# Performance work log

Measured on AMD Instinct MI355X. Metric: run time of the kernel, lower is better.

Reference implementation:

```python
"""Two layers of a hybrid diffusion / flow-matching backbone over latent tokens.

Each layer (weights shared between the context prefix and the latent tokens):
  1. macaron half-step SwiGLU FFN (residual weight 1/2), adaLN-modulated
  2. parallel head-group token mixing from ONE combined input projection:
       - 12 heads of 2-D neighbourhood attention (min(8,ROWS) x 16 clamped window,
         learned per-head 2-D relative position bias, QK-norm); latent queries see
         their window keys plus all context keys in one softmax; context queries
         see all context keys
       - 4 channel groups of FNet Fourier mixing (real part of the 2-D DFT over
         (positions, group channels)), followed by a per-group linear map
     outputs concatenated over head groups into ONE output projection
  3. macaron half-step SwiGLU FFN (residual weight 1/2), adaLN-modulated
Latent tokens are modulated by c, context tokens by the learned vector c_ctx.

Inputs:  x (BATCH, SEQ, D_MODEL), c (BATCH, D_MODEL), ctx (BATCH, CTX_LEN, D_MODEL),
         c_ctx (D_MODEL,), per-layer weights stacked on a leading DEPTH axis.
Output:  latent stream (BATCH, SEQ, D_MODEL).
"""
import jax, jax.numpy as jnp
from jax import lax

D_MODEL = 2048
BATCH = 4
SEQ = 2048
DEPTH = 2

CTX_LEN = 256
GRID_W = 64
HEAD_DIM = 128
D_MIX = D_MODEL
N_NA_HEADS = 12
NA_WIDTH = N_NA_HEADS * HEAD_DIM
N_FOUR_GROUPS = 4
FOUR_DIM = 128
FOUR_WIDTH = N_FOUR_GROUPS * FOUR_DIM
IN_WIDTH = 3 * NA_WIDTH + FOUR_WIDTH
WIN_ROWS = 8
WIN_COLS = 16
D_FF = 5632
N_MOD = 9
EPS = 1e-6


def _rms(x, w):
    xf = x.astype(jnp.float32)
    y = xf * lax.rsqrt(jnp.mean(xf * xf, axis=-1, keepdims=True) + EPS)
    return (y * w.astype(jnp.float32)).astype(x.dtype)


def _modulate(xn, shift, scale):
    return xn * (1 + scale) + shift


def _swiglu(h, wi, wo):
    g, u = jnp.split(h @ wi, 2, axis=-1)
    return (jax.nn.silu(g) * u) @ wo


def _heads(t, gain=None):
    B, L, _ = t.shape
    t = t.reshape(B, L, N_NA_HEADS, HEAD_DIM)
    return t if gain is None else _rms(t, gain)


def _fourier(f, w_four):
    B, L, _ = f.shape
    fg = f.reshape(B, L, N_FOUR_GROUPS, FOUR_DIM).transpose(0, 2, 1, 3).astype(jnp.float32)
    mixed = jnp.fft.fft2(fg, axes=(-2, -1), norm="ortho").real.astype(f.dtype)
    out = jnp.einsum('bglc,gcd->blgd', mixed, w_four)
    return out.reshape(B, L, FOUR_WIDTH)


def _ctx_attn(qc, kc, vc):
    B, L, H, Dh = qc.shape
    s = jnp.einsum('bqhd,bkhd->bhqk', qc, kc).astype(jnp.float32) * (Dh ** -0.5)
    p = jax.nn.softmax(s, axis=-1).astype(vc.dtype)
    return jnp.einsum('bhqk,bkhd->bqhd', p, vc).reshape(B, L, H * Dh)


def _na_latent(q, k, v, kc, vc, rpb, rows):
    B, N, H, Dh = q.shape
    kh = min(WIN_ROWS, rows)
    kw = WIN_COLS

    def grid(t):
        return t.reshape(B, rows, GRID_W, H, Dh).transpose(0, 3, 1, 2, 4)

    qg, kg, vg = grid(q), grid(k), grid(v)
    r = jnp.arange(rows)
    row_start = jnp.clip(r - kh // 2, 0, rows - kh)
    row_idx = row_start[:, None] + jnp.arange(kh)
    k_rows = jnp.take(kg, row_idx, axis=2)
    v_rows = jnp.take(vg, row_idx, axis=2)

    col = jnp.arange(GRID_W)
    col_start = jnp.clip(col - kw // 2, 0, GRID_W - kw)
    col_in = (col[None, :] >= col_start[:, None]) & (col[None, :] < col_start[:, None] + kw)
    dr = row_idx - r[:, None] + (WIN_ROWS - 1)
    dc = jnp.clip(col[None, :] - col[:, None], -(kw - 1), kw - 1) + (WIN_COLS - 1)
    bias = rpb[:, dr[:, None, :, None], dc[None, :, None, :]]

    scale = Dh ** -0.5
    s_win = jnp.einsum('bhrqd,bhrikd->bhrqik', qg, k_rows).astype(jnp.float32) * scale \
        + bias.astype(jnp.float32)
    s_win = jnp.where(col_in[:, None, :], s_win, -jnp.inf)
    s_ctx = jnp.einsum('bhrqd,bchd->bhrqc', qg, kc).astype(jnp.float32) * scale
    s = jnp.concatenate([s_win.reshape(B, H, rows, GRID_W, kh * GRID_W), s_ctx], axis=-1)
    p = jax.nn.softmax(s, axis=-1).astype(v.dtype)
    p_win = p[..., :kh * GRID_W].reshape(B, H, rows, GRID_W, kh, GRID_W)
    p_ctx = p[..., kh * GRID_W:]
    o = jnp.einsum('bhrqik,bhrikd->bhrqd', p_win, v_rows) \
        + jnp.einsum('bhrqc,bchd->bhrqd', p_ctx, vc)
    return o.transpose(0, 2, 3, 1, 4).reshape(B, N, H * Dh)


def setup_inputs(seed: int = 0) -> dict:
    key = jax.random.key(seed)
    ks = jax.random.split(key, 17)

    def nrm(k, shape, s):
        return jax.random.normal(k, shape, jnp.float32) * s

    return {
        "x": nrm(ks[0], (BATCH, SEQ, D_MODEL), 1.0),
        "c": nrm(ks[1], (BATCH, D_MODEL), 1.0),
        "ctx": nrm(ks[2], (BATCH, CTX_LEN, D_MODEL), 1.0),
        "c_ctx": nrm(ks[3], (D_MODEL,), 1.0),
        "w_mod": nrm(ks[4], (DEPTH, D_MODEL, N_MOD * D_MODEL), 0.5 * D_MODEL ** -0.5),
        "b_mod": nrm(ks[5], (DEPTH, N_MOD * D_MODEL), 0.02),
        "norm_w": 1.0 + nrm(ks[6], (DEPTH, 3, D_MODEL), 0.1),
        "ffn1_wi": nrm(ks[7], (DEPTH, D_MODEL, 2 * D_FF), D_MODEL ** -0.5),
        "ffn1_wo": nrm(ks[8], (DEPTH, D_FF, D_MODEL), D_FF ** -0.5),
        "w_in": nrm(ks[9], (DEPTH, D_MODEL, IN_WIDTH), D_MODEL ** -0.5),
        "q_norm_w": 1.0 + nrm(ks[10], (DEPTH, HEAD_DIM), 0.1),
        "k_norm_w": 1.0 + nrm(ks[11], (DEPTH, HEAD_DIM), 0.1),
        "rpb": nrm(ks[12], (DEPTH, N_NA_HEADS, 2 * WIN_ROWS - 1, 2 * WIN_COLS - 1), 0.5),
        "w_four": nrm(ks[13], (DEPTH, N_FOUR_GROUPS, FOUR_DIM, FOUR_DIM), FOUR_DIM ** -0.5),
        "w_out": nrm(ks[14], (DEPTH, D_MIX, D_MODEL), D_MIX ** -0.5),
        "ffn2_wi": nrm(ks[15], (DEPTH, D_MODEL, 2 * D_FF), D_MODEL ** -0.5),
        "ffn2_wo": nrm(ks[16], (DEPTH, D_FF, D_MODEL), D_FF ** -0.5),
    }


def reference(x, c, ctx, c_ctx, w_mod, b_mod, norm_w, ffn1_wi, ffn1_wo, w_in,
              q_norm_w, k_norm_w, rpb, w_four, w_out, ffn2_wi, ffn2_wo):
    B, N, D = x.shape
    rows = N // GRID_W
    xc = ctx
    for l in range(DEPTH):
        last = l == DEPTH - 1
        m = [t[:, None, :] for t in jnp.split(jax.nn.silu(c) @ w_mod[l] + b_mod[l], N_MOD, axis=-1)]
        mc = jnp.split(jax.nn.silu(c_ctx) @ w_mod[l] + b_mod[l], N_MOD, axis=-1)

        x = x + 0.5 * m[2] * _swiglu(_modulate(_rms(x, norm_w[l, 0]), m[0], m[1]), ffn1_wi[l], ffn1_wo[l])
        xc = xc + 0.5 * mc[2] * _swiglu(_modulate(_rms(xc, norm_w[l, 0]), mc[0], mc[1]), ffn1_wi[l], ffn1_wo[l])

        h = _modulate(_rms(x, norm_w[l, 1]), m[3], m[4]) @ w_in[l]
        q, k, v, f = jnp.split(h, [NA_WIDTH, 2 * NA_WIDTH, 3 * NA_WIDTH], axis=-1)
        hcn = _modulate(_rms(xc, norm_w[l, 1]), mc[3], mc[4])
        if last:
            kc, vc = jnp.split(hcn @ w_in[l][:, NA_WIDTH:3 * NA_WIDTH], 2, axis=-1)
        else:
            qc, kc, vc, fc = jnp.split(hcn @ w_in[l], [NA_WIDTH, 2 * NA_WIDTH, 3 * NA_WIDTH], axis=-1)
        kc_h = _heads(kc, k_norm_w[l])
        vc_h = _heads(vc)

        na = _na_latent(_heads(q, q_norm_w[l]), _heads(k, k_norm_w[l]), _heads(v), kc_h, vc_h, rpb[l], rows)
        y = jnp.concatenate([na, _fourier(f, w_four[l])], axis=-1) @ w_out[l]
        x = x + m[5] * y

        if not last:
            nac = _ctx_attn(_heads(qc, q_norm_w[l]), kc_h, vc_h)
            yc = jnp.concatenate([nac, _fourier(fc, w_four[l])], axis=-1) @ w_out[l]
            xc = xc + mc[5] * yc
            xc = xc + 0.5 * mc[8] * _swiglu(_modulate(_rms(xc, norm_w[l, 2]), mc[6], mc[7]), ffn2_wi[l], ffn2_wo[l])

        x = x + 0.5 * m[8] * _swiglu(_modulate(_rms(x, norm_w[l, 2]), m[6], m[7]), ffn2_wi[l], ffn2_wo[l])
    return x
```

## Files before the change

kernel.hip:

```cpp
#include <hip/hip_runtime.h>
#include <hip/hip_cooperative_groups.h>
#include <cstdio>
namespace cg = cooperative_groups;

#define LAS __attribute__((address_space(3)))
typedef unsigned short bf16_t;
typedef short bf16x8 __attribute__((ext_vector_type(8)));
typedef float f32x4 __attribute__((ext_vector_type(4)));
typedef float f32x2 __attribute__((ext_vector_type(2)));
typedef unsigned u32x4 __attribute__((ext_vector_type(4)));
typedef unsigned u32x2 __attribute__((ext_vector_type(2)));

#ifndef MULTI_LAUNCH
#define MULTI_LAUNCH 0
#endif
#ifndef REP_PH
#define REP_PH (-1)
#endif
#ifndef REP_N
#define REP_N 0
#endif
#define ATT_REP 1
#define DFT_REP 1
#define SYNC_REP 1
#define NORM_REP 1

constexpr int D = 2048, TL = 8192, TC = 1024, T = TL + TC, FF = 5632, NMODC = 9 * 2048;
constexpr int NTHR = 512;
constexpr int LDS_STAGE = 131072;
constexpr int LDS_BYTES = LDS_STAGE + 64;
constexpr float LOG2E = 1.4426950408889634f;

constexpr size_t SZ_MOD = (size_t)2 * 5 * NMODC * 4;
constexpr size_t OFF_BAR = 0;
constexpr size_t SZ_BAR = 16384;
constexpr size_t OFF_MOD = OFF_BAR + SZ_BAR;
constexpr size_t OFF_WCS = OFF_MOD + SZ_MOD;
constexpr size_t OFF_X = OFF_WCS + (size_t)2 * 4 * 2 * 128 * 128 * 4;
constexpr size_t OFF_A = OFF_X + (size_t)T * D * 4;
constexpr size_t OFF_H = OFF_A + (size_t)T * D * 2;
constexpr size_t OFF_QK = OFF_H + (size_t)T * FF * 2;
constexpr size_t OFF_VTL = OFF_QK + (size_t)T * 3072 * 2;
constexpr size_t OFF_VTC = OFF_VTL + (size_t)4 * 1536 * 2048 * 2;
constexpr size_t OFF_UTL = OFF_VTC + (size_t)4 * 1536 * 256 * 2;
constexpr size_t OFF_UTC = OFF_UTL + (size_t)2048 * 4096 * 2;
constexpr size_t OFF_CAT = OFF_UTC + (size_t)2048 * 512 * 2;
constexpr size_t OFF_DFTL = OFF_CAT + (size_t)T * D * 2;
constexpr size_t OFF_DFTC = OFF_DFTL + (size_t)2048 * 4096 * 2;
constexpr size_t OFF_W = OFF_DFTC + (size_t)256 * 512 * 2;
constexpr size_t WSZ_WI = (size_t)2 * FF * D * 2, WSZ_WO = (size_t)D * FF * 2, WSZ_QK = (size_t)3072 * D * 2, WSZ_VF = (size_t)2560 * D * 2, WSZ_OUT = (size_t)D * D * 2;
constexpr size_t WO_WI1 = 0, WO_WO1 = WO_WI1 + WSZ_WI, WO_QK = WO_WO1 + WSZ_WO, WO_VF = WO_QK + WSZ_QK, WO_OUT = WO_VF + WSZ_VF, WO_WI2 = WO_OUT + WSZ_OUT, WO_WO2 = WO_WI2 + WSZ_WI;
constexpr size_t WSZ_LAYER = WO_WO2 + WSZ_WO;
constexpr size_t OFF_PART = OFF_W + 2 * WSZ_LAYER;
constexpr size_t OFF_DUMMY = OFF_PART + (size_t)8 * 32 * 65536 * 4;
constexpr size_t WS_END = OFF_DUMMY + (size_t)T * D * 4;

struct Params {
    const float* x; const float* c; const float* ctx; const float* c_ctx; const float* w_mod; const float* b_mod; const float* norm_w;
    const float* ffn1_wi; const float* ffn1_wo; const float* w_in; const float* q_norm_w; const float* k_norm_w; const float* rpb; const float* w_four;
    const float* w_out; const float* ffn2_wi; const float* ffn2_wo;
    float* out; unsigned char* ws; int ph_lo, ph_hi;
};

typedef const __attribute__((address_space(4))) Params* PP;

__device__ __forceinline__ unsigned pk_bf16(float lo, float hi) { unsigned r; asm("v_cvt_pk_bf16_f32 %0, %1, %2" : "=v"(r) : "v"(lo), "v"(hi)); return r; }
__device__ __forceinline__ float bf_lo(unsigned u) { return __uint_as_float(u << 16); }
__device__ __forceinline__ float bf_hi(unsigned u) { return __uint_as_float(u & 0xffff0000u); }

namespace pg8 {
constexpr int BM = 256, BK = 64, HALF = 128, HTB = HALF * BK * 2, NXCD = 8, WGM = 8;
__device__ __forceinline__ int lds_byte(int r, int c) { const int st = (r >> 4) * 2 + (c >> 5), rr = r & 15, cc = c & 31, ob = rr * 64 + cc * 2; return st * 1024 + (ob ^ (((ob >> 9) & 1) << 5)); }
__device__ __forceinline__ void stage_rc(int b, int& R, int& C) { const int st = b / 1024, sb = b % 1024, swz = sb ^ (((sb >> 9) & 1) << 5); R = (st >> 1) * 16 + swz / 64; C = (st & 1) * 32 + (swz % 64) / 2; }
__device__ __forceinline__ int perm32(int rho) { const int n = rho >> 4, i = rho & 15; return 8 * (i >> 2) + 4 * n + (i & 3); }

struct Unit { const char* a; const char* b; int pm, pn, kind; };
__device__ __forceinline__ unsigned mkpk(int pm0, int nM, int pn0, int nN, int kind) { return (unsigned)pm0 | ((unsigned)nM << 6) | ((unsigned)pn0 << 12) | ((unsigned)nN << 18) | ((unsigned)kind << 24); }
struct MSched {
    const bf16_t* A0; const bf16_t* B0; const bf16_t* A1; const bf16_t* B1; const bf16_t* A2; const bf16_t* B2; const bf16_t* A3; const bf16_t* B3;
    unsigned pk0, pk1, pk2, pk3; int st1, st2, st3; int total, G, c; size_t tstep; size_t koff;
    __device__ __forceinline__ bool next(int i, Unit& u) const {
        const int L = i * G + c; if (L >= total) return false;
        const bf16_t* sA = A0; const bf16_t* sB = B0; unsigned spk = pk0; int sst = 0;
        if (L >= st1) { sA = A1; sB = B1; spk = pk1; sst = st1; }
        asm volatile("" : "+s"(sA), "+s"(sB), "+s"(spk), "+s"(sst));
        if (L >= st2) { sA = A2; sB = B2; spk = pk2; sst = st2; }
        asm volatile("" : "+s"(sA), "+s"(sB), "+s"(spk), "+s"(sst));
        if (L >= st3) { sA = A3; sB = B3; spk = pk3; sst = st3; }
        asm volatile("" : "+s"(sA), "+s"(sB), "+s"(spk), "+s"(sst));
        const int s_pm0 = spk & 63, s_nM = (spk >> 6) & 63, s_pn0 = (spk >> 12) & 63, s_nN = (spk >> 18) & 63, s_kind = spk >> 24;
        int wgid = L - sst; const int nwg = s_nM * s_nN;
        { const int q = nwg / NXCD, r = nwg % NXCD, xcd = wgid % NXCD, off = wgid / NXCD; wgid = (xcd < r ? xcd * (q + 1) : r * (q + 1) + (xcd - r) * q) + off; }
        const int nig = WGM * s_nN, gid = wgid / nig, fm = gid * WGM, gsz = (s_nM - fm) < WGM ? (s_nM - fm) : WGM;
        u.pm = s_pm0 + fm + ((wgid % nig) % gsz); u.pn = s_pn0 + (wgid % nig) / gsz; u.kind = s_kind;
        u.a = (const char*)sA + (size_t)u.pm * tstep + koff; u.b = (const char*)sB + (size_t)u.pn * tstep + koff; return true;
    }
};
__device__ __forceinline__ MSched sched1(const bf16_t* A, const bf16_t* Bt, int nM, int nN, int kind, int G, int c, size_t tstep) {
    MSched S; S.A0 = A; S.B0 = Bt; S.A1 = A; S.B1 = Bt; S.A2 = A; S.B2 = Bt; S.A3 = A; S.B3 = Bt; S.pk0 = S.pk1 = S.pk2 = S.pk3 = mkpk(0, nM, 0, nN, kind);
    S.st1 = S.st2 = S.st3 = 0x7fffffff; S.total = nM * nN; S.G = G; S.c = c; S.tstep = tstep; S.koff = 0; return S; }

template <class Epi>
__device__ __forceinline__ void gemm_phase(LAS unsigned char* lds, const int tid, const int K, const int ld, const MSched& S, const Epi& E) {
    const int wid = __builtin_amdgcn_readfirstlane(tid >> 6), lane = tid & 63, wr = wid >> 2, wc = wid & 3, fr = lane & 15, fq = lane >> 4;
    const int nt = K / BK;
    unsigned voffA[2], voffB[2];
#pragma unroll
// ... 215 lines not shown
}

__device__ __forceinline__ void mod_unit(LAS unsigned char* lds, const int tid, PP p, int l, int chunk, int kq, const int rep) {
    const int wave = tid >> 6, lane = tid & 63;
    LAS float* sc = (LAS float*)lds;
    LAS float* red = (LAS float*)(lds + 10240);
    for (int idx = tid; idx < 2560; idx += NTHR) { const int b = idx >> 9, k = idx & 511; const float cv = (b < 4) ? p->c[b * 2048 + kq * 512 + k] : p->c_ctx[kq * 512 + k];
        sc[idx] = cv / (1.0f + __expf(-cv)); }
    __syncthreads();
    const float* wp = p->w_mod + ((size_t)l * 2048 + kq * 512 + wave * 64) * NMODC + chunk * 256 + 4 * lane;
    f32x4 acc[5];
#pragma unroll
    for (int b = 0; b < 5; ++b) acc[b] = (f32x4){0.f, 0.f, 0.f, 0.f};
    for (int k0 = 0; k0 < 64; k0 += 8) {
        f32x4 w[8];
#pragma unroll
        for (int j = 0; j < 8; ++j) w[j] = __builtin_nontemporal_load((const f32x4*)(wp + (size_t)(k0 + j) * NMODC));
#pragma unroll
        for (int j = 0; j < 8; ++j)
#pragma unroll
            for (int b = 0; b < 5; ++b) acc[b] += w[j] * sc[b * 512 + wave * 64 + k0 + j];
    }
#pragma unroll
    for (int b = 0; b < 5; ++b) *(LAS f32x4*)(red + (wave * 5 + b) * 256 + 4 * lane) = acc[b];
    __syncthreads();
    float* mod = (float*)(p->ws + OFF_MOD) + (size_t)l * 5 * NMODC;
    for (int o = tid; o < 1280; o += NTHR) { const int b = o >> 8, cc = o & 255; float s = 0.f;
#pragma unroll
        for (int w = 0; w < 8; ++w) s += red[(w * 5 + b) * 256 + cc];
        if (kq == 0) s += p->b_mod[(size_t)l * NMODC + chunk * 256 + cc];
        if (rep == 0) atomicAdd(mod + (size_t)b * NMODC + chunk * 256 + cc, s); }
    __syncthreads();
}

__device__ __forceinline__ void wcs_unit(LAS unsigned char* lds, const int tid, PP p, int idx) {
    const int l = idx >> 3, g = (idx >> 1) & 3, cs = idx & 1;
    LAS float* tab = (LAS float*)lds;
    if (tid < 128) tab[tid] = (cs ? sinpif((float)tid * (1.0f / 64.0f)) : cospif((float)tid * (1.0f / 64.0f))) * 0.08838834764831845f;
    __syncthreads();
    const float* w4 = p->w_four + (size_t)(l * 4 + g) * 128 * 128;
    float* dst = (float*)(p->ws + OFF_WCS) + (size_t)((l * 4 + g) * 2 + cs) * 128 * 128;
    for (int o = tid; o < 128 * 128; o += NTHR) { const int cp = o >> 7, d = o & 127; float s = 0.f;
        for (int c = 0; c < 128; ++c) s += tab[(cp * c) & 127] * w4[c * 128 + d];
        dst[o] = s; }
    __syncthreads();
}
__device__ __forceinline__ void dft_unit(const int tid, PP p, int idx) {
    if (idx < 256) { bf16_t* dst = (bf16_t*)(p->ws + OFF_DFTL);
        for (int e = tid; e < 8 * 512; e += NTHR) { const int j = idx * 8 + (e >> 9), k8 = (e & 511) * 8; float v[8];
#pragma unroll
            for (int q = 0; q < 8; ++q) { const int k = k8 + q, kk = k & 2047, ph = (j * kk) & 2047; const float a = (float)ph * (1.0f / 1024.0f);
                v[q] = (k < 2048 ? cospif(a) : -sinpif(a)) * 0.022097086912079608f; }
            *(u32x4*)(dst + (size_t)j * 4096 + k8) = (u32x4){pk_bf16(v[0], v[1]), pk_bf16(v[2], v[3]), pk_bf16(v[4], v[5]), pk_bf16(v[6], v[7])}; }
    } else { bf16_t* dst = (bf16_t*)(p->ws + OFF_DFTC); const int r0 = (idx - 256) * 32;
        for (int e = tid; e < 32 * 64; e += NTHR) { const int j = r0 + (e >> 6), k8 = (e & 63) * 8; float v[8];
#pragma unroll
            for (int q = 0; q < 8; ++q) { const int k = k8 + q, kk = k & 255, ph = (j * kk) & 255; const float a = (float)ph * (1.0f / 128.0f);
                v[q] = (k < 256 ? cospif(a) : -sinpif(a)) * 0.0625f; }
            *(u32x4*)(dst + (size_t)j * 512 + k8) = (u32x4){pk_bf16(v[0], v[1]), pk_bf16(v[2], v[3]), pk_bf16(v[4], v[5]), pk_bf16(v[6], v[7])}; }
    }
}
__device__ __forceinline__ void fold_unit(LAS unsigned char* lds, const int tid, PP p, int idx) {
    const int l = idx >> 7, g = (idx >> 5) & 3, kt = idx & 31;
    LAS float* ws_ = (LAS float*)lds;
    const float* src = p->w_in + ((size_t)l * 2048 + kt * 64) * 5120 + 4608 + g * 128;
    for (int e = tid; e < 64 * 32; e += NTHR) { const int r = e >> 5, c4 = (e & 31) * 4; *(LAS f32x4*)(ws_ + r * 128 + c4) = *(const f32x4*)(src + (size_t)r * 5120 + c4); }
    __syncthreads();
    const int csd = tid & 255, kh = tid >> 8;
    const float* wcs = (const float*)(p->ws + OFF_WCS) + (size_t)((l * 4 + g) * 2 + (csd >> 7)) * 128 * 128 + (csd & 127);
    float acc[32];
#pragma unroll
    for (int j = 0; j < 32; ++j) acc[j] = 0.f;
    for (int c4 = 0; c4 < 128; c4 += 4) {
        const float w0 = wcs[(c4 + 0) * 128], w1 = wcs[(c4 + 1) * 128], w2 = wcs[(c4 + 2) * 128], w3 = wcs[(c4 + 3) * 128];
#pragma unroll
        for (int j = 0; j < 32; ++j) { const f32x4 v = *(const LAS f32x4*)(ws_ + (kh * 32 + j) * 128 + c4); acc[j] += v[0] * w0 + v[1] * w1 + v[2] * w2 + v[3] * w3; }
    }
    bf16_t* dst = (bf16_t*)(p->ws + OFF_W + (size_t)l * WSZ_LAYER + WO_VF) + (size_t)(1536 + g * 256 + csd) * D + kt * 64 + kh * 32;
#pragma unroll
    for (int j = 0; j < 4; ++j) *(u32x4*)(dst + 8 * j) = (u32x4){pk_bf16(acc[8 * j], acc[8 * j + 1]), pk_bf16(acc[8 * j + 2], acc[8 * j + 3]), pk_bf16(acc[8 * j + 4], acc[8 * j + 5]), pk_bf16(acc[8 * j + 6], acc[8 * j + 7])};
    __syncthreads();
}

constexpr int P0_MOD = 576, P0_WCS = 16, P0_DFT = 264, P0_TR_PER_LAYER = 5056;
constexpr int P0_TOTAL = P0_MOD + P0_WCS + P0_DFT + 2 * P0_TR_PER_LAYER;
__device__ __forceinline__ void prep_phase(LAS unsigned char* lds, const int tid, const int bx, PP p, const int rep) {
    for (int it = bx; it < P0_TOTAL; it += gridDim.x) {
        int i = it;
        if (i < P0_MOD) { const int l = i / 288, rem = i % 288; mod_unit(lds, tid, p, l, rem >> 2, rem & 3, rep); continue; }
        i -= P0_MOD;
        if (i < P0_WCS) { wcs_unit(lds, tid, p, i); continue; }
        i -= P0_WCS;
        if (i < P0_DFT) { dft_unit(tid, p, i); continue; }
        i -= P0_DFT;
        const int l = i / P0_TR_PER_LAYER; i -= l * P0_TR_PER_LAYER;
        bf16_t* wl = (bf16_t*)(p->ws + OFF_W + (size_t)l * WSZ_LAYER);
        if (i < 1408) { transpose_unit(lds, tid, p->ffn1_wi + (size_t)l * D * 2 * FF, 2 * FF, D, i % 32, (i / 32 + i % 32) % 44, wl + WO_WI1 / 2, nullptr, 1); continue; }
        i -= 1408;
        if (i < 704) { transpose_unit(lds, tid, p->ffn1_wo + (size_t)l * FF * D, D, FF, i % 88, (i / 88 + i % 88) % 8, wl + WO_WO1 / 2, nullptr, 0); continue; }
        i -= 704;
        if (i < 576) { transpose_unit(lds, tid, p->w_in + (size_t)l * D * 5120, 5120, D, i % 32, (i / 32 + i % 32) % 18, wl + WO_QK / 2, wl + WO_VF / 2, 2); continue; }
        i -= 576;
        if (i < 256) { transpose_unit(lds, tid, p->w_out + (size_t)l * D * D, D, D, i % 32, (i / 32 + i % 32) % 8, wl + WO_OUT / 2, nullptr, 0); continue; }
        i -= 256;
        if (i < 1408) { transpose_unit(lds, tid, p->ffn2_wi + (size_t)l * D * 2 * FF, 2 * FF, D, i % 32, (i / 32 + i % 32) % 44, wl + WO_WI2 / 2, nullptr, 1); continue; }
        i -= 1408;
        transpose_unit(lds, tid, p->ffn2_wo + (size_t)l * FF * D, D, FF, i % 88, (i / 88 + i % 88) % 8, wl + WO_WO2 / 2, nullptr, 0);
    }
}

constexpr size_t PPLANE = (size_t)32 * 65536;
__device__ __forceinline__ void norm_phase(const int tid, const int bx, unsigned char* ws, const float* xlat, const float* xctx, int nrows, const float* nw, const float* modl, int jshift,
                                           float* Xout, const float* P, const float* pgate, float pgs) {
    const int wave = tid >> 6, lane = tid & 63;
    bf16_t* A = (bf16_t*)(ws + OFF_A);
    for (int row = bx * 8 + wave; row < nrows; row += gridDim.x * 8) {
        const float* src = (row < TL ? xlat : xctx) + (size_t)row * D;
        const int b = row < TL ? (row >> 11) : 4;
        f32x4 v[8]; float ss = 0.f;
#pragma unroll
        for (int i = 0; i < 8; ++i) v[i] = *(const f32x4*)(src + 4 * (lane + 64 * i));
        if (P && row >= TL) {
            const int rr = row - TL; const float* pp = P + (size_t)((rr >> 8) * 8) * 65536 + (rr & 255) * 256 + 4 * lane;
#pragma unroll
            for (int i = 0; i < 8; ++i) { f32x4 a = (f32x4){0.f, 0.f, 0.f, 0.f};
#pragma unroll
                for (int ks = 0; ks < 8; ++ks) a += *(const f32x4*)(pp + (size_t)ks * PPLANE + (size_t)i * 65536);
                v[i] += a * (*(const f32x4*)(pgate + 4 * (lane + 64 * i)) * pgs); }
        }
        if (Xout && (P == nullptr || row >= TL)) {
#pragma unroll
            for (int i = 0; i < 8; ++i) *(f32x4*)(Xout + (size_t)row * D + 4 * (lane + 64 * i)) = v[i];
        }
#pragma unroll
        for (int i = 0; i < 8; ++i) ss += v[i][0] * v[i][0] + v[i][1] * v[i][1] + v[i][2] * v[i][2] + v[i][3] * v[i][3];
#pragma unroll
        for (int o = 32; o >= 1; o >>= 1) ss += __shfl_xor(ss, o);
        const float rstd = rsqrtf(ss * (1.0f / 2048.0f) + 1e-6f);
        const float* sh = modl + (size_t)b * NMODC + jshift * 2048; const float* scp = sh + 2048;
#pragma unroll
        for (int i = 0; i < 8; ++i) { const int col = 4 * (lane + 64 * i);
            const f32x4 w = *(const f32x4*)(nw + col), s1 = *(const f32x4*)(scp + col), s0 = *(const f32x4*)(sh + col);
            const f32x4 y = (v[i] * rstd * w) * (s1 + 1.0f) + s0;
            *(u32x2*)(A + (size_t)row * D + col) = (u32x2){pk_bf16(y[0], y[1]), pk_bf16(y[2], y[3])}; }
    }
}

typedef __bf16 bf2_t __attribute__((ext_vector_type(2)));
__device__ __forceinline__ float sumsq8(const u32x4& w, float s) {
#pragma unroll
    for (int i = 0; i < 4; ++i) { const float a = bf_lo(w[i]), b = bf_hi(w[i]); s = fmaf(a, a, s); s = fmaf(b, b, s); } return s; }

constexpr int AT_KP = 272, AT_VP = 144;
constexpr int AT_K = 0, AT_V = AT_K + 2 * 64 * AT_KP, AT_RK = AT_V + 2 * 128 * AT_VP, AT_BIAS = AT_RK + 512, AT_END = AT_BIAS + 2 * 480 * 4;
struct AtStage { u32x4 k[4], v[4]; };
__device__ __forceinline__ void at_load(AtStage& st, const bf16_t* QK, const bf16_t* VtL, const bf16_t* VtC, int c, int nwin, int b, int hp, int rs, int tid) {
    const int hs = hp * 2 + (tid >> 8), t8 = tid & 255;
    const bool win = c < nwin;
    const int ktok0 = win ? (b * 2048 + (rs + c) * 64) : (TL + b * 256 + 64 * (c - nwin));
    const bf16_t* kp = QK + (size_t)(ktok0 + (t8 >> 4)) * 3072 + 1536 + hs * 128 + 8 * (t8 & 15);
#pragma unroll
    for (int j = 0; j < 4; ++j) st.k[j] = *(const u32x4*)(kp + (size_t)(16 * j) * 3072);
    const bf16_t* vsrc = win ? (VtL + (size_t)(b * 1536 + hs * 128) * 2048 + (rs + c) * 64) : (VtC + (size_t)(b * 1536 + hs * 128) * 256 + 64 * (c - nwin));
    const int vpitch = win ? 2048 : 256;
    const bf16_t* vp = vsrc + (size_t)(t8 >> 3) * vpitch + 8 * (t8 & 7);
#pragma unroll
    for (int j = 0; j < 4; ++j) st.v[j] = *(const u32x4*)(vp + (size_t)(32 * j) * vpitch);
}
__device__ __forceinline__ void at_store(const AtStage& st, LAS unsigned char* lds, int tid) {
    const int sh = tid >> 8, t8 = tid & 255;
#pragma unroll
    for (int j = 0; j < 4; ++j) { const int row = (t8 >> 4) + 16 * j;
        float ss = sumsq8(st.k[j], 0.f); ss += __shfl_xor(ss, 1); ss += __shfl_xor(ss, 2); ss += __shfl_xor(ss, 4); ss += __shfl_xor(ss, 8);
        if ((t8 & 15) == 0) *(LAS float*)(lds + AT_RK + (sh * 64 + row) * 4) = rsqrtf(ss * (1.0f / 128.0f) + 1e-6f);
        *(LAS u32x4*)(lds + AT_K + (sh * 64 + row) * AT_KP + 16 * (t8 & 15)) = st.k[j]; }
#pragma unroll
    for (int j = 0; j < 4; ++j) *(LAS u32x4*)(lds + AT_V + (sh * 128 + (t8 >> 3) + 32 * j) * AT_VP + 16 * (t8 & 7)) = st.v[j];
}

__device__ __forceinline__ void attn_block(LAS unsigned char* lds, const int tid, const bf16_t* QK, const bf16_t* VtL, const bf16_t* VtC, bf16_t* CAT, const float* gq, const float* gk, const float* rpbl,
                                           int b, int hp, int r, int qg, bool ctxq) {
    const int lane = tid & 63, wave = tid >> 6, fr = lane & 15, fq = lane >> 4, hh = wave >> 2, qt = wave & 3, h = hp * 2 + hh;
    const int qtok = ctxq ? (TL + b * 256 + qg * 64 + qt * 16 + fr) : (b * 2048 + r * 64 + qt * 16 + fr);
    const int nwin = ctxq ? 0 : 8, nchunks = nwin + 4;
    const int rs = min(max(r - 4, 0), 24);
    AtStage st;
    at_load(st, QK, VtL, VtC, 0, nwin, b, hp, rs, tid);
    bf16x8 qf[4];
    {
        const u32x4* qp = (const u32x4*)(QK + (size_t)qtok * 3072 + h * 128 + 8 * fq);
// ... 59 lines not shown
            const u32x4 pw = (u32x4){pk_bf16(s[0], s[1]), pk_bf16(s[2], s[3]), pk_bf16(s[4], s[5]), pk_bf16(s[6], s[7])};
            const bf16x8 pf = __builtin_bit_cast(bf16x8, pw);
#pragma unroll
            for (int dt = 0; dt < 8; ++dt) { O[dt] *= alpha; O[dt] = __builtin_amdgcn_mfma_f32_16x16x32_bf16(__builtin_bit_cast(bf16x8, vv[dt]), pf, O[dt], 0, 0, 0); }
        }
        if (c + 1 < nchunks) { __syncthreads(); at_store(st, lds, tid); __syncthreads(); }
    }
    l_run += __shfl_xor(l_run, 16); l_run += __shfl_xor(l_run, 32);
    const float inv = 1.0f / l_run;
    bf16_t* op = CAT + (size_t)qtok * D + h * 128 + 4 * fq;
#pragma unroll
    for (int dt = 0; dt < 8; ++dt) *(u32x2*)(op + 16 * dt) = (u32x2){pk_bf16(O[dt][0] * inv, O[dt][1] * inv), pk_bf16(O[dt][2] * inv, O[dt][3] * inv)};
}

#define XB_TMO      128
#define XB_XCNT(j)  (256  + 64 * (j))
#define XB_XSUB(j)  (1280 + 64 * (j))
#define XB_XGEN(j)  (2304 + 64 * (j))
#define XB_TOP      3328
#define XB_TOPGEN   3392
#define XCD_BAR_WORDS 3456
#define XB_SPIN_CAP (1u << 20)
__device__ __forceinline__ unsigned xb_ld(unsigned* p)              { return __hip_atomic_load(p, __ATOMIC_RELAXED, __HIP_MEMORY_SCOPE_AGENT); }
__device__ __forceinline__ unsigned xb_add(unsigned* p, unsigned v) { return __hip_atomic_fetch_add(p, v, __ATOMIC_RELAXED, __HIP_MEMORY_SCOPE_AGENT); }
__device__ __forceinline__ unsigned xb_xcc_id() { return (unsigned)__builtin_amdgcn_s_getreg((3 << 11) | 20) & 0xFu; }
#define XB_SPIN(cond, bar) do { unsigned _sp = 0; while (cond) { __builtin_amdgcn_s_sleep(1); \
    if ((++_sp & 255u) == 0u) { if (xb_ld(&(bar)[XB_TMO])) break; if (_sp > XB_SPIN_CAP) { atomicAdd(&(bar)[XB_TMO], 1u); break; } } } } while (0)
struct XcdBarrier { unsigned* bar; unsigned x; volatile LAS unsigned* st; };
__device__ __forceinline__ XcdBarrier xcd_barrier_post(unsigned* bar, volatile LAS unsigned* st) {
    XcdBarrier b; b.bar = bar; b.x = xb_xcc_id(); b.st = st;
    if (threadIdx.x == 0) (void)xb_add(&bar[XB_XCNT(b.x)], 1u);
    return b;
}
__device__ __forceinline__ void xcd_barrier_complete(unsigned* bar, unsigned x, unsigned& nloc, unsigned& nx) {
    const unsigned G = gridDim.x * gridDim.y * gridDim.z;
    unsigned sum, cnt, mine, sp = 0u;
    for (;;) {
        sum = 0u; cnt = 0u; mine = 0u;
#pragma unroll
        for (unsigned j = 0; j < 16; ++j) { const unsigned c = xb_ld(&bar[XB_XCNT(j)]); sum += c; cnt += (c > 0u) ? 1u : 0u; mine = (j == x) ? c : mine; }
        if (sum == G) break;
        __builtin_amdgcn_s_sleep(1);
        if ((++sp & 255u) == 0u) { if (xb_ld(&bar[XB_TMO])) break; if (sp > XB_SPIN_CAP) { atomicAdd(&bar[XB_TMO], 1u); break; } }
    }
    nloc = mine > 0u ? mine : 1u; nx = cnt > 0u ? cnt : 1u;
}
__device__ __forceinline__ void xcd_barrier(const XcdBarrier& b) {
    asm volatile("s_waitcnt vmcnt(0)" ::: "memory");
    __syncthreads();
    if (threadIdx.x == 0) {
        unsigned* bar = b.bar;
        __builtin_amdgcn_s_waitcnt(0);
        unsigned nloc = b.st[0], nx = b.st[1];
        if (nloc == 0u) { xcd_barrier_complete(bar, b.x, nloc, nx); b.st[0] = nloc; b.st[1] = nx; }
        const unsigned old = xb_add(&bar[XB_XSUB(b.x)], 1u);
        const unsigned gen = old / nloc;
        if (old + 1u == (gen + 1u) * nloc) {
            __builtin_amdgcn_fence(__ATOMIC_RELEASE, "agent");
            asm volatile("s_waitcnt vmcnt(0)" ::: "memory");
            const unsigned og = xb_add(&bar[XB_TOP], 1u);
            const unsigned tg = og / nx;
            if (og + 1u == (tg + 1u) * nx) xb_add(&bar[XB_TOPGEN], 1u);
            else XB_SPIN(xb_ld(&bar[XB_TOPGEN]) == tg, bar);
            __builtin_amdgcn_fence(__ATOMIC_ACQUIRE, "agent");
            xb_add(&bar[XB_XGEN(b.x)], 1u);
            asm volatile("s_waitcnt vmcnt(0)" ::: "memory");
        } else {
            XB_SPIN(xb_ld(&bar[XB_XGEN(b.x)]) == gen, bar);
            __builtin_amdgcn_fence(__ATOMIC_ACQUIRE, "agent");
            asm volatile("s_waitcnt vmcnt(0)" ::: "memory");
        }
    }
    __syncthreads();
}

__global__ void __launch_bounds__(NTHR, 2) fwd_megakernel(Params p_unused) {
    extern __shared__ __attribute__((aligned(16))) unsigned char lds_raw[];
    LAS unsigned char* lds = (LAS unsigned char*)lds_raw;
    cg::grid_group grid = cg::this_grid();
    const int G = gridDim.x;
    const int ph_lo = p_unused.ph_lo, ph_hi = p_unused.ph_hi;
    if (threadIdx.x < 16) ((LAS unsigned*)(lds + LDS_STAGE))[threadIdx.x] = 0u;
    __syncthreads();
    const XcdBarrier xbar = xcd_barrier_post((unsigned*)(p_unused.ws + OFF_BAR), (volatile LAS unsigned*)(lds + LDS_STAGE));
    for (int ph = ph_lo; ph < ph_hi; ++ph)
    for (int rep = 0; rep < ((ph == REP_PH) ? 1 + REP_N : 1); ++rep) {
        if (ph > ph_lo || rep > 0) for (int sr = 0; sr < SYNC_REP; ++sr) { if (ph == 1 && rep == 0 && sr == 0) grid.sync(); else xcd_barrier(xbar); }
        PP p = (PP)__builtin_amdgcn_kernarg_segment_ptr(); asm volatile("" : "+s"(p));
        int tid = threadIdx.x, bx = blockIdx.x; unsigned char* ws = p->ws;
        asm volatile("" : "+v"(tid)); asm volatile("" : "+s"(bx)); asm volatile("" : "+s"(ws));
        const int wave = tid >> 6, lane = tid & 63;
    float* X = (float*)(ws + OFF_X); bf16_t* A = (bf16_t*)(ws + OFF_A); bf16_t* H = (bf16_t*)(ws + OFF_H); bf16_t* QK = (bf16_t*)(ws + OFF_QK);
    bf16_t* VtL = (bf16_t*)(ws + OFF_VTL); bf16_t* VtC = (bf16_t*)(ws + OFF_VTC); bf16_t* UtL = (bf16_t*)(ws + OFF_UTL); bf16_t* UtC = (bf16_t*)(ws + OFF_UTC);
    bf16_t* CAT = (bf16_t*)(ws + OFF_CAT); const bf16_t* DFTL = (const bf16_t*)(ws + OFF_DFTL); const bf16_t* DFTC = (const bf16_t*)(ws + OFF_DFTC);
    const float* MOD = (const float*)(ws + OFF_MOD);

        if (ph == 0) { prep_phase(lds, tid, bx, p, rep); continue; }
        const int l = (ph - 1) / 10, sp = (ph - 1) % 10; const bool last = (l == 1);
        const float* modl = MOD + (size_t)l * 5 * NMODC;
        const unsigned char* wl = ws + OFF_W + (size_t)l * WSZ_LAYER;
        if (sp == 0 || sp == 3 || sp == 7) {
            if (ph == 1) for (int it = bx; it < 256; it += G) fold_unit(lds, tid, p, it);
            const bool first = (ph == 1);
            const int nrows = (last && sp == 7) ? TL : T;
            const bool pend = !first && !(last && sp == 7);
            const float* pgate = (sp == 0) ? MOD + 4 * NMODC + 8 * 2048 : modl + 4 * NMODC + (sp == 3 ? 2 : 5) * 2048;
            for (int nrep = 0; nrep < NORM_REP; ++nrep)
            norm_phase(tid, bx, ws, first ? p->x : X, first ? p->ctx - (size_t)TL * D : X, nrows, p->norm_w + (size_t)(l * 3 + (sp == 0 ? 0 : sp == 3 ? 1 : 2)) * D, modl, sp == 0 ? 0 : sp == 3 ? 3 : 6,
                       (nrep == 0 && (first || pend)) ? X : nullptr, (nrep == 0 && pend) ? (const float*)(ws + OFF_PART) : nullptr, pgate, sp == 7 ? 1.0f : 0.5f);
        } else if (sp == 1 || sp == 8) {
            const int nM = (last && sp == 8) ? 32 : 36;
            const pg8::MSched S = pg8::sched1(A, (const bf16_t*)(wl + (sp == 1 ? WO_WI1 : WO_WI2)), nM, 44, 0, G, bx, (size_t)256 * D * 2);
            pg8::EpiSwiglu E{H};
            pg8::gemm_phase(lds, tid, D, D, S, E);
        } else if (sp == 2 || sp == 9 || sp == 6) {
            const bool fin = last && sp == 9; const bool hasctx = !(last && sp != 2);
            const bf16_t* Am = (sp == 6) ? CAT : H; const int K = (sp == 6) ? D : FF;
            const bf16_t* Bm = (const bf16_t*)(wl + (sp == 2 ? WO_WO1 : sp == 9 ? WO_WO2 : WO_OUT));
            float* dummy = (float*)(ws + OFF_DUMMY);
            {
                const pg8::MSched S = pg8::sched1(Am, Bm, 32, 8, 0, G, bx, (size_t)256 * K * 2);
                pg8::EpiRes E{X, rep ? dummy : fin ? p->out : X, rep ? dummy : X, modl + (sp == 2 ? 2 : sp == 6 ? 5 : 8) * 2048, sp == 6 ? 1.0f : 0.5f, nullptr};
                pg8::gemm_phase(lds, tid, K, K, S, E);
            }
            if (hasctx) {
                for (int su = bx; su < 256; su += G) {
                    const int ks = su & 7, tile = su >> 3;
                    const int np = (sp == 6) ? 2 : (ks < 4 ? 6 : 5), p0 = (sp == 6) ? 2 * ks : (ks < 4 ? 6 * ks : 24 + 5 * (ks - 4));
                    pg8::MSched S = pg8::sched1(Am, Bm, 36, 8, 0, 1 << 20, 0, (size_t)256 * K * 2);
                    S.pk0 = S.pk1 = S.pk2 = S.pk3 = pg8::mkpk(32 + (tile >> 3), 1, tile & 7, 1, 0); S.total = 1; S.koff = (size_t)p0 * 256;
                    pg8::EpiRes E{X, dummy, dummy, modl, 0.f, (float*)(ws + OFF_PART) + (size_t)ks * PPLANE};
                    pg8::gemm_phase(lds, tid, np * 128, K, S, E);
                }
            }
        } else if (sp == 4) {
            const bf16_t* Wqk = (const bf16_t*)(wl + WO_QK); const bf16_t* Wvf = (const bf16_t*)(wl + WO_VF);
            pg8::MSched S; S.G = G; S.c = bx; S.tstep = (size_t)256 * D * 2; S.koff = 0;
            S.A0 = A; S.B0 = Wqk; S.A1 = Wvf; S.B1 = A; S.A2 = A; S.B2 = Wqk; S.A3 = Wvf; S.B3 = A;
            S.pk0 = pg8::mkpk(0, last ? 32 : 36, 0, 12, 0); S.pk1 = pg8::mkpk(0, 10, 0, last ? 32 : 36, 1); S.pk2 = pg8::mkpk(32, 4, 6, 6, 0); S.pk3 = pg8::mkpk(0, 6, 32, 4, 1);
            S.st1 = last ? 384 : 432; S.st2 = last ? 704 : 0x7fffffff; S.st3 = last ? 728 : 0x7fffffff; S.total = last ? 752 : 792;
            pg8::EpiWin E{ws};
            pg8::gemm_phase(lds, tid, D, D, S, E);
        } else {
            for (int drep = 0; drep < DFT_REP; ++drep)
            if (bx < 64 || (!last && bx < 72)) {
                const bool dl = bx < 64; const int K = dl ? 4096 : 512;
                const pg8::MSched S = pg8::sched1(dl ? DFTL : DFTC, dl ? UtL : UtC, dl ? 8 : 1, 8, dl ? 0 : 1, dl ? 64 : 8, dl ? bx : bx - 64, (size_t)256 * K * 2);
                pg8::EpiDft E{CAT};
#ifndef NO_G4
                pg8::gemm_phase(lds, tid, K, K, S, E);
#endif
            }
            for (int arep = 0; arep < ATT_REP; ++arep)
            if (bx >= 64) {
                const int nitems = last ? 768 : 768 + 96;
                const float* gq = p->q_norm_w + l * 128; const float* gk = p->k_norm_w + l * 128; const float* rpbl = p->rpb + (size_t)l * 12 * 465;
                for (int it = bx - 64; it < nitems; it += G - 64) {
                    if (it < 768) { const int hp = it % 6, rb = it / 6; attn_block(lds, tid, QK, VtL, VtC, CAT, gq, gk, rpbl, rb >> 5, hp, rb & 31, 0, false); }
                    else { const int j = it - 768, hp = j % 6, qg = (j / 6) & 3, b = j / 24; attn_block(lds, tid, QK, VtL, VtC, CAT, gq, gk, rpbl, b, hp, 0, qg, true); }
                }
            }
        }
    }
}

extern "C" void kernel_launch(void* const* d_in, const int* in_sizes, int n_in, void* d_out, int out_size, void* d_ws, size_t ws_size, hipStream_t stream) {
    static int grid_blocks = 0;
    if (!grid_blocks) {
        int dev = 0, cus = 0, per_cu = 0;
        hipGetDevice(&dev);
        hipDeviceGetAttribute(&cus, hipDeviceAttributeMultiprocessorCount, dev);
        hipFuncSetAttribute((const void*)fwd_megakernel, hipFuncAttributeMaxDynamicSharedMemorySize, LDS_BYTES);
        hipOccupancyMaxActiveBlocksPerMultiprocessor(&per_cu, (const void*)fwd_megakernel, NTHR, LDS_BYTES);
        if (per_cu < 1) { fprintf(stderr, "occupancy query says %d blocks/CU\n", per_cu); per_cu = 1; }
        grid_blocks = cus * 1;
        if (ws_size < WS_END) fprintf(stderr, "workspace too small: %zu < %zu\n", ws_size, (size_t)WS_END);
    }
    Params p{};
    p.x = (const float*)d_in[0]; p.c = (const float*)d_in[1]; p.ctx = (const float*)d_in[2]; p.c_ctx = (const float*)d_in[3]; p.w_mod = (const float*)d_in[4]; p.b_mod = (const float*)d_in[5];
    p.norm_w = (const float*)d_in[6]; p.ffn1_wi = (const float*)d_in[7]; p.ffn1_wo = (const float*)d_in[8]; p.w_in = (const float*)d_in[9]; p.q_norm_w = (const float*)d_in[10];
    p.k_norm_w = (const float*)d_in[11]; p.rpb = (const float*)d_in[12]; p.w_four = (const float*)d_in[13]; p.w_out = (const float*)d_in[14]; p.ffn2_wi = (const float*)d_in[15]; p.ffn2_wo = (const float*)d_in[16];
    p.out = (float*)d_out; p.ws = (unsigned char*)d_ws;
    (void)hipMemsetAsync((char*)d_ws + OFF_BAR, 0, SZ_BAR + SZ_MOD, stream);
#if MULTI_LAUNCH
    for (int ph = 0; ph < 21; ++ph) { p.ph_lo = ph; p.ph_hi = ph + 1; hipLaunchKernelGGL(fwd_megakernel, dim3(grid_blocks), dim3(NTHR), LDS_BYTES, stream, p); }
#else
    p.ph_lo = 0; p.ph_hi = 21;
    void* args[] = {&p};
    hipError_t e = hipLaunchCooperativeKernel((const void*)fwd_megakernel, dim3(grid_blocks), dim3(NTHR), args, LDS_BYTES, stream);
    if (e != hipSuccess) fprintf(stderr, "cooperative launch failed: %s (grid %d)\n", hipGetErrorString(e), grid_blocks);
#endif
}
```

Baseline: 3.854 ms.

## Spread weight transpose conversion across later phases to overlap with compute

The prep phase now transposes only layer-0 FFN1 input weights up front. All remaining weight conversions and the DFT setup are distributed as conv_range calls into idle or tail blocks of later phases (SwiGLU GEMM, input projection, DFT, attention), so they overlap with compute instead of sitting on the critical path. The XCD barrier state is rebuilt at each barrier rather than kept live across the loop, which lowers register pressure. Attention work items are reordered to group head-pairs and row blocks for better locality. This risks the conversions landing on blocks that then lag at barriers, and the correctness depends on each weight being converted before the phase that first uses it.

Result: faster. 3.758 ms (-2.5%).

```diff
diff --git a/kernel.hip b/kernel.hip
--- a/kernel.hip
+++ b/kernel.hip
@@ -23,6 +23,8 @@
 #define ATT_REP 1
 #define DFT_REP 1
 #define SYNC_REP 1
+#define TAIL_REP 1
+#define MAIN_REP 1
 #define NORM_REP 1
 
 constexpr int D = 2048, TL = 8192, TC = 1024, T = TL + TC, FF = 5632, NMODC = 9 * 2048;
@@ -404,30 +406,40 @@
     __syncthreads();
 }
 
-constexpr int P0_MOD = 576, P0_WCS = 16, P0_DFT = 264, P0_TR_PER_LAYER = 5056;
-constexpr int P0_TOTAL = P0_MOD + P0_WCS + P0_DFT + 2 * P0_TR_PER_LAYER;
+constexpr int CV_WI1_0 = 0, CV_WO1_0 = 1408, CV_WIN_0 = 2112, CV_DFT = 2688, CV_WOUT_0 = 2952, CV_WI2_0 = 3208, CV_WO2_0 = 4616, CV_WI1_1 = 5320, CV_WO1_1 = 6728, CV_WIN_1 = 7432, CV_WOUT_1 = 8008,
+              CV_WI2_1 = 8264, CV_WO2_1 = 9672, CV_END = 10376;
+__device__ __forceinline__ void conv_unit(LAS unsigned char* lds, const int tid, PP p, int idx) {
+    if (idx >= CV_DFT && idx < CV_WOUT_0) { dft_unit(tid, p, idx - CV_DFT); return; }
+    const int l = idx >= CV_WI1_1;
+    bf16_t* wl = (bf16_t*)(p->ws + OFF_W + (size_t)l * WSZ_LAYER);
+    int i;
+    if (l == 0) {
+        if (idx < CV_WO1_0) { i = idx; transpose_unit(lds, tid, p->ffn1_wi, 2 * FF, D, i % 32, (i / 32 + i % 32) % 44, wl + WO_WI1 / 2, nullptr, 1); }
+        else if (idx < CV_WIN_0) { i = idx - CV_WO1_0; transpose_unit(lds, tid, p->ffn1_wo, D, FF, i % 88, (i / 88 + i % 88) % 8, wl + WO_WO1 / 2, nullptr, 0); }
+        else if (idx < CV_DFT) { i = idx - CV_WIN_0; transpose_unit(lds, tid, p->w_in, 5120, D, i % 32, (i / 32 + i % 32) % 18, wl + WO_QK / 2, wl + WO_VF / 2, 2); }
+        else if (idx < CV_WI2_0) { i = idx - CV_WOUT_0; transpose_unit(lds, tid, p->w_out, D, D, i % 32, (i / 32 + i % 32) % 8, wl + WO_OUT / 2, nullptr, 0); }
+        else if (idx < CV_WO2_0) { i = idx - CV_WI2_0; transpose_unit(lds, tid, p->ffn2_wi, 2 * FF, D, i % 32, (i / 32 + i % 32) % 44, wl + WO_WI2 / 2, nullptr, 1); }
+        else { i = idx - CV_WO2_0; transpose_unit(lds, tid, p->ffn2_wo, D, FF, i % 88, (i / 88 + i % 88) % 8, wl + WO_WO2 / 2, nullptr, 0); }
+    } else {
+        if (idx < CV_WO1_1) { i = idx - CV_WI1_1; transpose_unit(lds, tid, p->ffn1_wi + (size_t)D * 2 * FF, 2 * FF, D, i % 32, (i / 32 + i % 32) % 44, wl + WO_WI1 / 2, nullptr, 1); }
+        else if (idx < CV_WIN_1) { i = idx - CV_WO1_1; transpose_unit(lds, tid, p->ffn1_wo + (size_t)FF * D, D, FF, i % 88, (i / 88 + i % 88) % 8, wl + WO_WO1 / 2, nullptr, 0); }
+        else if (idx < CV_WOUT_1) { i = idx - CV_WIN_1; transpose_unit(lds, tid, p->w_in + (size_t)D * 5120, 5120, D, i % 32, (i / 32 + i % 32) % 18, wl + WO_QK / 2, wl + WO_VF / 2, 2); }
+        else if (idx < CV_WI2_1) { i = idx - CV_WOUT_1; transpose_unit(lds, tid, p->w_out + (size_t)D * D, D, D, i % 32, (i / 32 + i % 32) % 8, wl + WO_OUT / 2, nullptr, 0); }
+        else if (idx < CV_WO2_1) { i = idx - CV_WI2_1; transpose_unit(lds, tid, p->ffn2_wi + (size_t)D * 2 * FF, 2 * FF, D, i % 32, (i / 32 + i % 32) % 44, wl + WO_WI2 / 2, nullptr, 1); }
+        else { i = idx - CV_WO2_1; transpose_unit(lds, tid, p->ffn2_wo + (size_t)FF * D, D, FF, i % 88, (i / 88 + i % 88) % 8, wl + WO_WO2 / 2, nullptr, 0); }
+    }
+}
+__device__ __forceinline__ void conv_range(LAS unsigned char* lds, const int tid, PP p, int lo, int hi, int rank, int nb) { for (int i = lo + rank; i < hi; i += nb) conv_unit(lds, tid, p, i); }
+
+constexpr int P0_MOD = 576, P0_WCS = 16;
 __device__ __forceinline__ void prep_phase(LAS unsigned char* lds, const int tid, const int bx, PP p, const int rep) {
-    for (int it = bx; it < P0_TOTAL; it += gridDim.x) {
+    for (int it = bx; it < P0_MOD + P0_WCS + CV_WO1_0; it += gridDim.x) {
         int i = it;
         if (i < P0_MOD) { const int l = i / 288, rem = i % 288; mod_unit(lds, tid, p, l, rem >> 2, rem & 3, rep); continue; }
         i -= P0_MOD;
         if (i < P0_WCS) { wcs_unit(lds, tid, p, i); continue; }
         i -= P0_WCS;
-        if (i < P0_DFT) { dft_unit(tid, p, i); continue; }
-        i -= P0_DFT;
-        const int l = i / P0_TR_PER_LAYER; i -= l * P0_TR_PER_LAYER;
-        bf16_t* wl = (bf16_t*)(p->ws + OFF_W + (size_t)l * WSZ_LAYER);
-        if (i < 1408) { transpose_unit(lds, tid, p->ffn1_wi + (size_t)l * D * 2 * FF, 2 * FF, D, i % 32, (i / 32 + i % 32) % 44, wl + WO_WI1 / 2, nullptr, 1); continue; }
-        i -= 1408;
-        if (i < 704) { transpose_unit(lds, tid, p->ffn1_wo + (size_t)l * FF * D, D, FF, i % 88, (i / 88 + i % 88) % 8, wl + WO_WO1 / 2, nullptr, 0); continue; }
-        i -= 704;
-        if (i < 576) { transpose_unit(lds, tid, p->w_in + (size_t)l * D * 5120, 5120, D, i % 32, (i / 32 + i % 32) % 18, wl + WO_QK / 2, wl + WO_VF / 2, 2); continue; }
-        i -= 576;
-        if (i < 256) { transpose_unit(lds, tid, p->w_out + (size_t)l * D * D, D, D, i % 32, (i / 32 + i % 32) % 8, wl + WO_OUT / 2, nullptr, 0); continue; }
-        i -= 256;
-        if (i < 1408) { transpose_unit(lds, tid, p->ffn2_wi + (size_t)l * D * 2 * FF, 2 * FF, D, i % 32, (i / 32 + i % 32) % 44, wl + WO_WI2 / 2, nullptr, 1); continue; }
-        i -= 1408;
-        transpose_unit(lds, tid, p->ffn2_wo + (size_t)l * FF * D, D, FF, i % 88, (i / 88 + i % 88) % 8, wl + WO_WO2 / 2, nullptr, 0);
+        conv_unit(lds, tid, p, i);
     }
 }
 
@@ -653,10 +665,12 @@
     const int ph_lo = p_unused.ph_lo, ph_hi = p_unused.ph_hi;
     if (threadIdx.x < 16) ((LAS unsigned*)(lds + LDS_STAGE))[threadIdx.x] = 0u;
     __syncthreads();
-    const XcdBarrier xbar = xcd_barrier_post((unsigned*)(p_unused.ws + OFF_BAR), (volatile LAS unsigned*)(lds + LDS_STAGE));
+    (void)xcd_barrier_post((unsigned*)(p_unused.ws + OFF_BAR), (volatile LAS unsigned*)(lds + LDS_STAGE));
     for (int ph = ph_lo; ph < ph_hi; ++ph)
     for (int rep = 0; rep < ((ph == REP_PH) ? 1 + REP_N : 1); ++rep) {
-        if (ph > ph_lo || rep > 0) for (int sr = 0; sr < SYNC_REP; ++sr) { if (ph == 1 && rep == 0 && sr == 0) grid.sync(); else xcd_barrier(xbar); }
+        if (ph > ph_lo || rep > 0) for (int sr = 0; sr < SYNC_REP; ++sr) { if (ph == 1 && rep == 0 && sr == 0) grid.sync(); else {
+            XcdBarrier xb; unsigned char* wsb = p_unused.ws; asm volatile("" : "+s"(wsb));
+            xb.bar = (unsigned*)(wsb + OFF_BAR); xb.x = xb_xcc_id(); xb.st = (volatile LAS unsigned*)(lds + LDS_STAGE); xcd_barrier(xb); } }
         PP p = (PP)__builtin_amdgcn_kernarg_segment_ptr(); asm volatile("" : "+s"(p));
         int tid = threadIdx.x, bx = blockIdx.x; unsigned char* ws = p->ws;
         asm volatile("" : "+v"(tid)); asm volatile("" : "+s"(bx)); asm volatile("" : "+s"(ws));
@@ -684,16 +698,21 @@
             const pg8::MSched S = pg8::sched1(A, (const bf16_t*)(wl + (sp == 1 ? WO_WI1 : WO_WI2)), nM, 44, 0, G, bx, (size_t)256 * D * 2);
             pg8::EpiSwiglu E{H};
             pg8::gemm_phase(lds, tid, D, D, S, E);
+            if (sp == 1 && !last) { if (bx >= 48) conv_range(lds, tid, p, CV_WO1_0, CV_WI2_0, bx - 48, G - 48); }
+            else if (sp == 8 && !last) { if (bx >= 48) conv_range(lds, tid, p, 5936, 7808, bx - 48, G - 48); }
+            else if (sp == 1 && last) { if (bx >= 48) conv_range(lds, tid, p, 7808, CV_WO2_1, bx - 48, G - 48); }
+            else { if (bx >= 128) conv_range(lds, tid, p, 10312, CV_END, bx - 128, G - 128); }
         } else if (sp == 2 || sp == 9 || sp == 6) {
             const bool fin = last && sp == 9; const bool hasctx = !(last && sp != 2);
             const bf16_t* Am = (sp == 6) ? CAT : H; const int K = (sp == 6) ? D : FF;
             const bf16_t* Bm = (const bf16_t*)(wl + (sp == 2 ? WO_WO1 : sp == 9 ? WO_WO2 : WO_OUT));
             float* dummy = (float*)(ws + OFF_DUMMY);
-            {
+            for (int mrep = 0; mrep < MAIN_REP; ++mrep) {
                 const pg8::MSched S = pg8::sched1(Am, Bm, 32, 8, 0, G, bx, (size_t)256 * K * 2);
-                pg8::EpiRes E{X, rep ? dummy : fin ? p->out : X, rep ? dummy : X, modl + (sp == 2 ? 2 : sp == 6 ? 5 : 8) * 2048, sp == 6 ? 1.0f : 0.5f, nullptr};
+                pg8::EpiRes E{X, (rep || mrep) ? dummy : fin ? p->out : X, rep ? dummy : X, modl + (sp == 2 ? 2 : sp == 6 ? 5 : 8) * 2048, sp == 6 ? 1.0f : 0.5f, nullptr};
                 pg8::gemm_phase(lds, tid, K, K, S, E);
             }
+            for (int trep = 0; trep < TAIL_REP; ++trep)
             if (hasctx) {
                 for (int su = bx; su < 256; su += G) {
                     const int ks = su & 7, tile = su >> 3;
@@ -712,6 +731,7 @@
             S.st1 = last ? 384 : 432; S.st2 = last ? 704 : 0x7fffffff; S.st3 = last ? 728 : 0x7fffffff; S.total = last ? 752 : 792;
             pg8::EpiWin E{ws};
             pg8::gemm_phase(lds, tid, D, D, S, E);
+            if (!last && bx >= 24) conv_range(lds, tid, p, CV_WI2_0, 5296, bx - 24, G - 24);
         } else {
             for (int drep = 0; drep < DFT_REP; ++drep)
             if (bx < 64 || (!last && bx < 72)) {
@@ -722,12 +742,15 @@
                 pg8::gemm_phase(lds, tid, K, K, S, E);
 #endif
             }
+            if (bx < 64) { if (!last) conv_range(lds, tid, p, 5296, 5936, bx, 64); else conv_range(lds, tid, p, CV_WO2_1, 10312, bx, 64); }
             for (int arep = 0; arep < ATT_REP; ++arep)
             if (bx >= 64) {
                 const int nitems = last ? 768 : 768 + 96;
                 const float* gq = p->q_norm_w + l * 128; const float* gk = p->k_norm_w + l * 128; const float* rpbl = p->rpb + (size_t)l * 12 * 465;
                 for (int it = bx - 64; it < nitems; it += G - 64) {
-                    if (it < 768) { const int hp = it % 6, rb = it / 6; attn_block(lds, tid, QK, VtL, VtC, CAT, gq, gk, rpbl, rb >> 5, hp, rb & 31, 0, false); }
+                    if (it < 768) {
+                        const int a = it % 192, x = a & 7, j = a >> 3, hp = 3 * (x & 1) + j % 3, r = 8 * (x >> 1) + j / 3;
+                        attn_block(lds, tid, QK, VtL, VtC, CAT, gq, gk, rpbl, it / 192, hp, r, 0, false); }
                     else { const int j = it - 768, hp = j % 6, qg = (j / 6) & 3, b = j / 24; attn_block(lds, tid, QK, VtL, VtC, CAT, gq, gk, rpbl, b, hp, 0, qg, true); }
                 }
             }
```
